# Optimization experiments

Measured on AMD Instinct MI355X. Metric: run time of the kernel, lower is better.

Reference implementation:

```python
import math
import jax, jax.numpy as jnp
from jax import lax

D_MODEL = 2048
BATCH = 16
SEQ = 256
DEPTH = 2
DEC_BATCH = 8
DEC_SEQ = 2048
PAST_LEN = 512

GRID_W = 64
D_A = D_MODEL // 2
EMB_DIM = 33
N_BANDS = (EMB_DIM - 1) // 2
FILTER_FF = 64
DECAY_TARGET = 1e-2
FAST_DECAY_PCT = 0.3
SLOW_DECAY_PCT = 1.5
MAX_DECAY = math.log(DECAY_TARGET) / FAST_DECAY_PCT
MIN_DECAY = math.log(DECAY_TARGET) / SLOW_DECAY_PCT
N_HEADS = 8
QK_NOPE = 128
ROPE_DIM = 64
V_DIM = 128
Q_LORA = D_MODEL // 4
KV_LORA = D_MODEL // 8
D_B = N_HEADS * V_DIM
ROPE_THETA = 10000.0
ROPE_HALF = ROPE_DIM // 2
AXIS_PAIRS = ROPE_HALF // 2
ATTN_SCALE = (QK_NOPE + ROPE_DIM) ** -0.5
Q_BLOCK = 128
D_C = D_MODEL // 2
D_FF = 5632
EPS = 1e-6
N_IN = 3 * D_A + Q_LORA + KV_LORA + ROPE_DIM + 3 * D_C + 3 * D_MODEL
SPLIT_IDX = (3 * D_A,
             3 * D_A + Q_LORA,
             3 * D_A + Q_LORA + KV_LORA,
             3 * D_A + Q_LORA + KV_LORA + ROPE_DIM,
             3 * D_A + Q_LORA + KV_LORA + ROPE_DIM + 3 * D_C)


def rmsnorm(x, g):
    xf = x.astype(jnp.float32)
    y = xf * lax.rsqrt(jnp.mean(xf * xf, axis=-1, keepdims=True) + EPS)
    return y.astype(x.dtype) * g


def dwconv3(x, w):
    xp = jnp.pad(x, ((0, 0), (1, 1), (0, 0)))
    return xp[:, :-2] * w[0] + x * w[1] + xp[:, 2:] * w[2]


def axial_rope(L):
    rows = L // GRID_W
    row = jnp.repeat(jnp.arange(rows, dtype=jnp.float32), GRID_W)
    col = jnp.tile(jnp.arange(GRID_W, dtype=jnp.float32), rows)
    inv = ROPE_THETA ** (-jnp.arange(AXIS_PAIRS, dtype=jnp.float32) / AXIS_PAIRS)
    ang = jnp.concatenate([row[:, None] * inv, col[:, None] * inv], axis=-1)
    return jnp.cos(ang), jnp.sin(ang)


def apply_rope(x, cos, sin):
    cos = cos.astype(x.dtype)
    sin = sin.astype(x.dtype)
    x1, x2 = x[..., :ROPE_HALF], x[..., ROPE_HALF:]
    return jnp.concatenate([x1 * cos - x2 * sin, x1 * sin + x2 * cos], axis=-1)


def hyena_filter(L, lp):
    f32 = jnp.float32
    t_idx = jnp.arange(L, dtype=f32)
    t_norm = t_idx / max(L - 1, 1)
    w = 2.0 * math.pi * t_idx / L
    bands = jnp.linspace(1e-4, N_BANDS - 1, N_BANDS, dtype=f32)
    ang = w[:, None] * bands[None, :]
    z = jnp.concatenate([t_norm[:, None], jnp.cos(ang), -jnp.sin(ang)], axis=-1)
    freq = lp['hy_f_freq'].astype(f32)
    hdn = jnp.sin(freq[0] * (z @ lp['hy_f_w1'].astype(f32) + lp['hy_f_b1'].astype(f32)))
    hdn = jnp.sin(freq[1] * (hdn @ lp['hy_f_w2'].astype(f32) + lp['hy_f_b2'].astype(f32)))
    hf = hdn @ lp['hy_f_w3'].astype(f32) + lp['hy_f_b3'].astype(f32)
    deltas = jnp.abs(jnp.linspace(MIN_DECAY, MAX_DECAY, D_A, dtype=f32))
    window = jnp.exp(-t_norm[:, None] * deltas[None, :])
    hf = hf * jnp.concatenate([window, window], axis=-1)
    h_fwd, h_bwd = hf[:, :D_A], hf[:, D_A:]
    k = jnp.concatenate([h_fwd, jnp.zeros((1, D_A), f32), h_bwd[:0:-1]], axis=0)
    return k / jnp.sum(jnp.abs(k), axis=0, keepdims=True)


def long_conv(u, k):
    L = u.shape[1]
    uf = jnp.fft.rfft(u.astype(jnp.float32), n=2 * L, axis=1)
    kf = jnp.fft.rfft(k, n=2 * L, axis=0)
    y = jnp.fft.irfft(uf * kf[None], n=2 * L, axis=1)[:, :L]
    return y.astype(u.dtype)


def mla_attend(q_lat, q_pe, keys_c, keys_pe):
    B, Lq, H, C = q_lat.shape
    nb = Lq // Q_BLOCK
    qlb = q_lat.reshape(B, nb, Q_BLOCK, H, C).swapaxes(0, 1)
    qpb = q_pe.reshape(B, nb, Q_BLOCK, H, ROPE_DIM).swapaxes(0, 1)

    def block(args):
        ql, qp = args
        s = (jnp.einsum('bqhc,bkc->bhqk', ql, keys_c)
             + jnp.einsum('bqhr,bkr->bhqk', qp, keys_pe)).astype(jnp.float32) * ATTN_SCALE
        p = jax.nn.softmax(s, axis=-1).astype(keys_c.dtype)
        return jnp.einsum('bhqk,bkc->bqhc', p, keys_c)

    out = lax.map(block, (qlb, qpb))
    return out.swapaxes(0, 1).reshape(B, Lq, H, C)


def token_mix(h, lp, rope, ctx_kv):
    Bsz, L, _ = h.shape
    proj = h @ lp['w_in']
    hy_in, cq, ckv, kpe, sc_in, gates = jnp.split(proj, SPLIT_IDX, axis=-1)
    hy = dwconv3(hy_in, lp['hy_conv_w']) + lp['hy_conv_b']
    x0, x1, v = jnp.split(hy, 3, axis=-1)
    zz = x1 * v
    y_a = x0 * (long_conv(zz, hyena_filter(L, lp)) + zz * lp['hy_bias'])
    q = (rmsnorm(cq, lp['q_norm']) @ lp['w_uq']).reshape(Bsz, L, N_HEADS, QK_NOPE + ROPE_DIM)
    q_nope, q_pe = q[..., :QK_NOPE], q[..., QK_NOPE:]
    ckv_n = rmsnorm(ckv, lp['kv_norm'])
    if rope is not None:
        cos, sin = rope
        q_pe = apply_rope(q_pe, cos[:, None, :], sin[:, None, :])
        kpe_r = apply_rope(kpe, cos, sin)
    else:
        kpe_r = kpe
    if ctx_kv is not None:
        keys_c = jnp.concatenate([ckv_n, ctx_kv[0]], axis=1)
        keys_pe = jnp.concatenate([kpe_r, ctx_kv[1]], axis=1)
    else:
        keys_c, keys_pe = ckv_n, kpe_r
    w_ukv = lp['w_ukv'].reshape(KV_LORA, N_HEADS, QK_NOPE + V_DIM)
    q_lat = jnp.einsum('blhn,chn->blhc', q_nope, w_ukv[..., :QK_NOPE])
    o_lat = mla_attend(q_lat, q_pe, keys_c, keys_pe)
    y_b = jnp.einsum('blhc,chv->blhv', o_lat, w_ukv[..., QK_NOPE:]).reshape(Bsz, L, D_B)
    b_g, c_g, u = jnp.split(sc_in, 3, axis=-1)
    y_c = b_g * dwconv3(c_g * u, lp['sc_conv_w'])
    g_a, g_b, g_c = jnp.split(gates, 3, axis=-1)
    m = (jax.nn.sigmoid(g_a) * (y_a @ lp['w_br_a'])
         + jax.nn.sigmoid(g_b) * (y_b @ lp['w_br_b'])
         + jax.nn.sigmoid(g_c) * (y_c @ lp['w_br_c']))
    return m @ lp['w_o'], (ckv_n, kpe)


def conv_ffn(h, lp):
    uu = dwconv3(h @ lp['ffn_up'], lp['ffn_conv_w']) + lp['ffn_conv_b']
    g, v = jnp.split(uu, 2, axis=-1)
    return (jax.nn.silu(g) * v) @ lp['ffn_down']


def trunk_layer(x, cvec, lp, rope, ctx_kv):
    mod = jax.nn.silu(cvec) @ lp['ada_w'] + lp['ada_b']
    sh1, sc1, g1, sh2, sc2, g2 = jnp.split(mod[:, None, :], 6, axis=-1)
    h = rmsnorm(x, lp['norm_mix_pre']) * (1.0 + sc1) + sh1
    o, kv = token_mix(h, lp, rope, ctx_kv)
    x = x + g1 * rmsnorm(o, lp['norm_mix_post'])
    h = rmsnorm(x, lp['norm_ffn_pre']) * (1.0 + sc2) + sh2
    x = x + g2 * rmsnorm(conv_ffn(h, lp), lp['norm_ffn_post'])
    return x, kv


def setup_inputs(seed: int = 0) -> dict:
    key = jax.random.key(seed)
    ks = iter(jax.random.split(key, 64))

    def nrm(shape, scale):
        return jax.random.normal(next(ks), shape, jnp.float32) * scale

    def gain(shape):
        return 1.0 + nrm(shape, 0.05)

    return {
        'x_prompt': nrm((BATCH, SEQ, D_MODEL), 1.0),
        'x_sample': nrm((DEC_BATCH, DEC_SEQ, D_MODEL), 1.0),
        'c': nrm((DEC_BATCH, D_MODEL), 1.0),
        'cache_ckv': nrm((DEC_BATCH, DEPTH, PAST_LEN, KV_LORA), 1.0),
        'cache_kpe': nrm((DEC_BATCH, DEPTH, PAST_LEN, ROPE_DIM), 1.0),
        'c_ctx': nrm((D_MODEL,), 1.0),
        'ada_w': nrm((DEPTH, D_MODEL, 6 * D_MODEL), 0.5 * D_MODEL ** -0.5),
        'ada_b': nrm((DEPTH, 6 * D_MODEL), 0.01),
        'norm_mix_pre': gain((DEPTH, D_MODEL)),
        'norm_mix_post': gain((DEPTH, D_MODEL)),
        'norm_ffn_pre': gain((DEPTH, D_MODEL)),
        'norm_ffn_post': gain((DEPTH, D_MODEL)),
        'w_in': nrm((DEPTH, D_MODEL, N_IN), D_MODEL ** -0.5),
        'hy_conv_w': nrm((DEPTH, 3, 3 * D_A), 3 ** -0.5),
        'hy_conv_b': nrm((DEPTH, 3 * D_A), 0.01),
        'hy_f_w1': nrm((DEPTH, EMB_DIM, FILTER_FF), EMB_DIM ** -0.5),
        'hy_f_b1': nrm((DEPTH, FILTER_FF), 0.01),
        'hy_f_w2': nrm((DEPTH, FILTER_FF, FILTER_FF), FILTER_FF ** -0.5),
        'hy_f_b2': nrm((DEPTH, FILTER_FF), 0.01),
        'hy_f_w3': nrm((DEPTH, FILTER_FF, 2 * D_A), FILTER_FF ** -0.5),
        'hy_f_b3': nrm((DEPTH, 2 * D_A), 0.01),
        'hy_f_freq': gain((DEPTH, 2, FILTER_FF)),
        'hy_bias': nrm((DEPTH, D_A), 0.1),
        'q_norm': gain((DEPTH, Q_LORA)),
        'kv_norm': gain((DEPTH, KV_LORA)),
        'w_uq': nrm((DEPTH, Q_LORA, N_HEADS * (QK_NOPE + ROPE_DIM)), Q_LORA ** -0.5),
        'w_ukv': nrm((DEPTH, KV_LORA, N_HEADS * (QK_NOPE + V_DIM)), KV_LORA ** -0.5),
        'sc_conv_w': nrm((DEPTH, 3, D_C), 3 ** -0.5),
        'w_br_a': nrm((DEPTH, D_A, D_MODEL), D_A ** -0.5),
        'w_br_b': nrm((DEPTH, D_B, D_MODEL), D_B ** -0.5),
        'w_br_c': nrm((DEPTH, D_C, D_MODEL), D_C ** -0.5),
        'w_o': nrm((DEPTH, D_MODEL, D_MODEL), D_MODEL ** -0.5),
        'ffn_up': nrm((DEPTH, D_MODEL, 2 * D_FF), D_MODEL ** -0.5),
        'ffn_conv_w': nrm((DEPTH, 3, 2 * D_FF), 3 ** -0.5),
        'ffn_conv_b': nrm((DEPTH, 2 * D_FF), 0.01),
        'ffn_down': nrm((DEPTH, D_FF, D_MODEL), D_FF ** -0.5),
    }


def reference(x_prompt, x_sample, c, cache_ckv, cache_kpe, c_ctx, ada_w, ada_b,
# ... rest of the reference not shown
```

## Files before the change

### kernel.hip

```cpp
#include <hip/hip_runtime.h>
#include <hip/hip_cooperative_groups.h>
#include <cstdio>
namespace cg = cooperative_groups;

#define LAS __attribute__((address_space(3)))
typedef unsigned short bf16_t;
typedef short bf16x8 __attribute__((ext_vector_type(8)));
typedef float f32x4 __attribute__((ext_vector_type(4)));
typedef float f32x16 __attribute__((ext_vector_type(16)));
typedef unsigned u32x4 __attribute__((ext_vector_type(4)));
typedef unsigned u32x2 __attribute__((ext_vector_type(2)));
typedef float f32x2 __attribute__((ext_vector_type(2)));

constexpr int DM = 2048, MP = 4096, MS = 16384, MT = 20480, NLAYER = 2;
constexpr int LP = 256, LS = 2048, BP = 16, BS = 8, PAST = 512, LKS = 2560;
constexpr int NIN = 13120, NGATE0 = 6976, PA_LD = 7168, GATE_LD = 6144;
constexpr int DFF = 5632, UU_LD = 11264;
constexpr int KROWS = 24576;
constexpr int NTHREADS = 512;
constexpr int LDS_BYTES = 131072 + 16;

enum { I_XP = 0, I_XS, I_C, I_CCKV, I_CKPE, I_CCTX, I_ADAW, I_ADAB, I_NMPRE, I_NMPOST, I_NFPRE, I_NFPOST, I_WIN, I_HCW, I_HCB,
       I_FW1, I_FB1, I_FW2, I_FB2, I_FW3, I_FB3, I_FFREQ, I_HBIAS, I_QN, I_KVN, I_WUQ, I_WUKV, I_SCW, I_WBRA, I_WBRB, I_WBRC,
       I_WO, I_FUP, I_FCW, I_FCB, I_FDN, N_INPUTS };

constexpr size_t E_WIN = (size_t)13312 * 2048, E_WUQ = (size_t)1536 * 512, E_WUKV = (size_t)2048 * 256, E_WBR = (size_t)2048 * 1024,
                 E_WO = (size_t)2048 * 2048, E_WUP = (size_t)11264 * 2048, E_WDN = (size_t)2048 * 5632;
constexpr size_t W_IN = 0, W_UQ = W_IN + E_WIN * 2, W_UKV = W_UQ + E_WUQ * 2, W_BRA = W_UKV + E_WUKV * 2, W_BRB = W_BRA + E_WBR * 2,
                 W_BRC = W_BRB + E_WBR * 2, W_O = W_BRC + E_WBR * 2, W_UP = W_O + E_WO * 2, W_DN = W_UP + E_WUP * 2, W_END = W_DN + E_WDN * 2;
constexpr size_t S_MOD = W_END, SZ_MOD = (size_t)NLAYER * 16 * 9 * 12288 * 4;
constexpr size_t S_KTS = S_MOD + SZ_MOD, S_KTP = S_KTS + (size_t)1024 * 4096 * 4, S_PARTS = S_KTP + (size_t)1024 * 512 * 4,
                 S_PARTP = S_PARTS + (size_t)64 * 2048 * 4, S_ROPE = S_PARTP + (size_t)8 * 2048 * 4, S_BAR = S_ROPE + (size_t)2 * 2048 * 32 * 4, S_COMB = S_BAR + 16384, S_SCALE = S_COMB + (size_t)NLAYER * 3 * 9 * 3 * 2048 * 4, S_TAIL = S_SCALE + 8192, S_END = S_TAIL + 512;
constexpr size_t AR = S_END;
constexpr size_t SZ_H = (size_t)MT * 2048 * 2;
constexpr size_t A_H = AR, A_UU = AR + SZ_H, A_ACT = A_UU + (size_t)MT * UU_LD * 2, AR_END = A_ACT + (size_t)MT * DFF * 2;
constexpr size_t A_PROJA = A_UU;
constexpr size_t A_Q = A_UU, A_KN = A_Q + (size_t)MT * 1536 * 2, A_VT = A_KN + (size_t)KROWS * 1024 * 2, A_YCT = A_VT + (size_t)KROWS * 1024 * 2;
constexpr size_t A_GATES = A_UU, A_M32 = A_GATES + (size_t)MT * GATE_LD * 2, A_MBF = A_H, A_F32 = A_UU;
constexpr size_t A_S = A_M32 + (size_t)MT * 2048 * 4;
constexpr size_t A_ZZT = A_S, A_X0S = A_ZZT + (size_t)MT * 1024 * 2, A_CQN = A_X0S + (size_t)MT * 1024 * 2, A_KEYSC = A_CQN + (size_t)MT * 512 * 2,
                 A_KPER = A_KEYSC + (size_t)KROWS * 256 * 2, A_YC = A_KPER + (size_t)KROWS * 64 * 2, A_YA = A_YC + (size_t)MT * 1024 * 2,
                 A_OATT = A_YA + (size_t)MT * 1024 * 2, A_SEND = A_OATT + (size_t)MT * 1024 * 2;
static_assert(A_SEND <= AR_END, "arena overflow");
static_assert(A_YCT + (size_t)MT * 1024 * 2 <= A_M32, "arena overlap");
constexpr size_t WS_NEED = AR_END;
static_assert(WS_NEED <= 967590400ull, "workspace too large");

struct Params {
    const float* in[N_INPUTS];
    float* out;
    unsigned char* ws;
};

__device__ __forceinline__ unsigned cvt_pk_bf16(float lo, float hi) { unsigned r; asm volatile("v_cvt_pk_bf16_f32 %0, %1, %2" : "=v"(r) : "v"(lo), "v"(hi)); return r; }
__device__ __forceinline__ bf16_t f2bf(float f) { return (bf16_t)(cvt_pk_bf16(f, 0.f) & 0xffffu); }
__device__ __forceinline__ float bf_lo(unsigned w) { return __uint_as_float(w << 16); }
__device__ __forceinline__ float bf_hi(unsigned w) { return __uint_as_float(w & 0xffff0000u); }
__device__ __forceinline__ void unpack8(const u32x4 v, float* f) { f[0] = bf_lo(v.x); f[1] = bf_hi(v.x); f[2] = bf_lo(v.y); f[3] = bf_hi(v.y); f[4] = bf_lo(v.z); f[5] = bf_hi(v.z); f[6] = bf_lo(v.w); f[7] = bf_hi(v.w); }
__device__ __forceinline__ u32x4 pack8(const float* f) { u32x4 r; r.x = cvt_pk_bf16(f[0], f[1]); r.y = cvt_pk_bf16(f[2], f[3]); r.z = cvt_pk_bf16(f[4], f[5]); r.w = cvt_pk_bf16(f[6], f[7]); return r; }
__device__ __forceinline__ float shx(float v, int mask, int lane) { return __int_as_float(__builtin_amdgcn_ds_bpermute((lane ^ mask) << 2, __float_as_int(v))); }
__device__ __forceinline__ float wave_sum(float v, int lane) {
#pragma unroll
    for (int o = 32; o >= 1; o >>= 1) v += shx(v, o, lane);
    return v;
}
__device__ __forceinline__ int otid(int wv) { int t; asm volatile("v_mbcnt_lo_u32_b32 %0, -1, 0\n\tv_mbcnt_hi_u32_b32 %0, -1, %0" : "=v"(t)); return wv * 64 + t; }
__device__ __forceinline__ int obid() { int t = blockIdx.x; asm volatile("" : "+s"(t)); return t; }
__device__ __forceinline__ float sigmoidf_(float x) { return 1.0f / (1.0f + __expf(-x)); }
__device__ __forceinline__ float siluf_(float x) { return x / (1.0f + __expf(-x)); }

namespace pg8 {
constexpr int BM = 256, BK = 64, HALF = 128, HTB = HALF * BK * 2, STAGE_BYTES = 8 * HTB, NXCD = 8, WGM = 8;
__host__ __device__ __forceinline__ int lds_byte(int r, int c) { const int st = (r >> 4) * 2 + (c >> 5), rr = r & 15, cc = c & 31, ob = rr * 64 + cc * 2; return st * 1024 + (ob ^ (((ob >> 9) & 1) << 5)); }
__host__ __device__ __forceinline__ void stage_rc(int b, int& R, int& C) { const int st = b / 1024, sb = b % 1024, swz = sb ^ (((sb >> 9) & 1) << 5); R = (st >> 1) * 16 + swz / 64; C = (st & 1) * 32 + (swz % 64) / 2; }
struct Unit { int pm, pn, kh; };
struct Gemm { const bf16_t* A; const bf16_t* Bt; int M, N, K; };
struct StaticOrder {
    int nM, nN, nwg, G, c, nfull;
    __device__ void init(int M, int N, int G_, int c_, bool split = false) { nM = M / BM; nN = N / BM; nwg = nM * nN; G = G_; c = c_;
        nfull = nwg; if (split) { const int rem = nwg % G; if (rem > 0 && 2 * rem <= G) nfull = nwg - rem; } }
    __device__ void tile_of(int wgid, Unit& u) const {
        { const int q = nwg / NXCD, r = nwg % NXCD, xcd = wgid % NXCD, off = wgid / NXCD; wgid = (xcd < r ? xcd * (q + 1) : r * (q + 1) + (xcd - r) * q) + off; }
        const int nig = WGM * nN, gid = wgid / nig, fm = gid * WGM, gsz = (nM - fm) < WGM ? (nM - fm) : WGM;
        u.pm = fm + ((wgid % nig) % gsz); u.pn = (wgid % nig) / gsz;
    }
    __device__ bool next(int i, Unit& u) const {
        const long L = (long)i * G + c;
        int tile = (int)L, kh = -1; bool ok = L < nwg;
        if (L >= nfull) { const long h = L - nfull; ok = h < 2 * (long)(nwg - nfull); tile = nfull + (int)(h >> 1); kh = (int)(h & 1); }
        if (!ok) return false;
        int pm, pn;
        { int wgid = tile; const int q = nwg / NXCD, r = nwg % NXCD, xcd = wgid % NXCD, off = wgid / NXCD; wgid = (xcd < r ? xcd * (q + 1) : r * (q + 1) + (xcd - r) * q) + off;
          const int nig = WGM * nN, gid = wgid / nig, fm = gid * WGM, gsz = (nM - fm) < WGM ? (nM - fm) : WGM;
          pm = fm + ((wgid % nig) % gsz); pn = (wgid % nig) / gsz; }
        u.pm = pm; u.pn = pn; u.kh = kh; return true;
    }
};
template <class Epi>
__device__ __forceinline__ void gemm_phase(int wv, LAS unsigned char* lds, const Gemm g, const StaticOrder& S, const Epi& E) {
    const int tid = otid(wv), wid = __builtin_amdgcn_readfirstlane(tid >> 6), lane = tid & 63, wr = wid >> 2, wc = wid & 3, fr = lane & 15, fq = lane >> 4;
    const int K = g.K, nt = K / BK;
    unsigned voffA[2];
#pragma unroll
    for (int i = 0; i < 2; ++i) { int R, C; stage_rc(tid * 16 + i * 8192, R, C); voffA[i] = (unsigned)(R * K + C) * 2u; }
    const size_t kstep = (size_t)(BK * 2);
    const size_t hstep = (size_t)HALF * K * 2;
    const size_t tstep = 2 * hstep;
    const unsigned ldsw = (unsigned)wid * 1024u;
    const int aoff = lds_byte(wr * 64 + fr, fq * 8), boff = lds_byte(wc * 32 + fr, fq * 8);
#define PG8_SA(b, h) (((b) * 2 + (h)) * HTB)
#define PG8_SB(b, h) ((4 + (b) * 2 + (h)) * HTB)
#define PG8_STAGE(bufoff, gbase, voff) do { _Pragma("unroll") for (int _i = 0; _i < 2; ++_i) \
        __builtin_amdgcn_global_load_lds((const unsigned*)((const char*)(gbase) + (voff)[_i]), (LAS unsigned*)(lds + (bufoff) + ldsw + _i * 8192), 16, 0, 0); } while (0)
#define PG8_LDA(dst, b, h) do { _Pragma("unroll") for (int m = 0; m < 4; ++m) _Pragma("unroll") for (int k = 0; k < 2; ++k) dst[m][k] = *(const LAS bf16x8*)(lds + PG8_SA(b, h) + aoff + m * 2048 + k * 1024); } while (0)
#define PG8_LDB(dst, b, h) do { _Pragma("unroll") for (int n = 0; n < 2; ++n) _Pragma("unroll") for (int k = 0; k < 2; ++k) dst[n][k] = *(const LAS bf16x8*)(lds + PG8_SB(b, h) + boff + n * 2048 + k * 1024); } while (0)
#define PG8_MMA(ai, bj, At, Bt) do { __builtin_amdgcn_s_setprio(1); _Pragma("unroll") for (int m = 0; m < 4; ++m) _Pragma("unroll") for (int n = 0; n < 2; ++n) _Pragma("unroll") for (int k = 0; k < 2; ++k) \
        acc[ai][bj][m][n] = __builtin_amdgcn_mfma_f32_16x16x32_bf16(Bt[n][k], At[m][k], acc[ai][bj][m][n], 0, 0, 0); __builtin_amdgcn_s_setprio(0); } while (0)
#define PG8_WAIT_V(n) asm volatile("s_waitcnt vmcnt(" #n ")" ::: "memory")
#define PG8_WAIT_L(n) asm volatile("s_waitcnt lgkmcnt(" #n ")" ::: "memory")
#define PG8_BAR __builtin_amdgcn_s_barrier()
#define PG8_SCHED __builtin_amdgcn_sched_barrier(0)
    Unit cur, nxt; int ui = 0;
    if (!S.next(0, cur)) return;
    f32x4 acc[2][2][4][2];
#pragma unroll
    for (int a = 0; a < 2; ++a)
#pragma unroll
        for (int b = 0; b < 2; ++b)
#pragma unroll
            for (int m = 0; m < 4; ++m)
#pragma unroll
                for (int n = 0; n < 2; ++n) acc[a][b][m][n] = (f32x4){0.f, 0.f, 0.f, 0.f};
    bf16x8 At[4][2], B0[2][2], B1[2][2];
    const size_t khoff = (size_t)(nt / 2) * kstep;
    const char* cA = (const char*)g.A + (size_t)cur.pm * tstep + (cur.kh == 1 ? khoff : 0); const char* cB = (const char*)g.Bt + (size_t)cur.pn * tstep + (cur.kh == 1 ? khoff : 0);
    PG8_STAGE(PG8_SB(0, 0), cB, voffA); PG8_STAGE(PG8_SA(0, 0), cA, voffA); PG8_STAGE(PG8_SB(0, 1), cB + hstep, voffA); PG8_STAGE(PG8_SA(0, 1), cA + hstep, voffA);
    if (wr == 1) PG8_BAR;
    PG8_WAIT_V(4); PG8_BAR;
    PG8_STAGE(PG8_SB(1, 0), cB + kstep, voffA); PG8_STAGE(PG8_SA(1, 0), cA + kstep, voffA); PG8_STAGE(PG8_SB(1, 1), cB + hstep + kstep, voffA);
    PG8_WAIT_V(6); PG8_BAR;
    for (;;) {
        const bool has_next = S.next(ui + 1, nxt);
        const char* nA = has_next ? (const char*)g.A + (size_t)nxt.pm * tstep + (nxt.kh == 1 ? khoff : 0) : cA; const char* nB = has_next ? (const char*)g.Bt + (size_t)nxt.pn * tstep + (nxt.kh == 1 ? khoff : 0) : cB;
        const int ntu = (cur.kh < 0) ? nt : (nt >> 1);
        for (int t = 0; t < ntu; t += 2) {
            const bool last = (t == ntu - 2);
            const char* a1 = cA + (size_t)(t + 1) * kstep;
            const char* a2 = last ? nA : cA + (size_t)(t + 2) * kstep; const char* b2 = last ? nB : cB + (size_t)(t + 2) * kstep;
            const char* a3 = a2 + kstep; const char* b3 = b2 + kstep;
            PG8_LDB(B0, 0, 0); PG8_SCHED; PG8_LDA(At, 0, 0); PG8_STAGE(PG8_SA(1, 1), a1 + hstep, voffA);
            PG8_WAIT_L(8); PG8_BAR; PG8_WAIT_L(0); PG8_MMA(0, 0, At, B0); PG8_BAR; PG8_SCHED;
            PG8_LDB(B1, 0, 1); PG8_STAGE(PG8_SB(0, 0), b2, voffA);
            PG8_BAR; PG8_WAIT_L(0); PG8_MMA(0, 1, At, B1); PG8_BAR;
            PG8_LDA(At, 0, 1); PG8_STAGE(PG8_SA(0, 0), a2, voffA);
            PG8_BAR; PG8_WAIT_L(0); PG8_MMA(1, 0, At, B0); PG8_BAR; PG8_SCHED;
            PG8_STAGE(PG8_SB(0, 1), b2 + hstep, voffA);
            PG8_WAIT_V(6); PG8_BAR; PG8_MMA(1, 1, At, B1); PG8_BAR;
            PG8_LDB(B0, 1, 0); PG8_SCHED; PG8_LDA(At, 1, 0); PG8_STAGE(PG8_SA(0, 1), a2 + hstep, voffA);
            PG8_WAIT_L(8); PG8_BAR; PG8_WAIT_L(0); PG8_MMA(0, 0, At, B0); PG8_BAR; PG8_SCHED;
            PG8_LDB(B1, 1, 1); PG8_STAGE(PG8_SB(1, 0), b3, voffA);
            PG8_BAR; PG8_WAIT_L(0); PG8_MMA(0, 1, At, B1); PG8_BAR;
            PG8_LDA(At, 1, 1); PG8_STAGE(PG8_SA(1, 0), a3, voffA);
            PG8_BAR; PG8_WAIT_L(0); PG8_MMA(1, 0, At, B0); PG8_BAR; PG8_SCHED;
            PG8_STAGE(PG8_SB(1, 1), b3 + hstep, voffA);
            PG8_WAIT_V(6); PG8_BAR; PG8_MMA(1, 1, At, B1); PG8_BAR;
        }
        { const int t2 = otid(wv); const int l2 = t2 & 63, w2 = __builtin_amdgcn_readfirstlane(t2 >> 6); E(acc, cur, w2 >> 2, w2 & 3, l2 & 15, l2 >> 4); }
        if (!has_next) break;
#pragma unroll
        for (int a = 0; a < 2; ++a)
#pragma unroll
            for (int b = 0; b < 2; ++b)
#pragma unroll
                for (int m = 0; m < 4; ++m)
#pragma unroll
                    for (int n = 0; n < 2; ++n) acc[a][b][m][n] = (f32x4){0.f, 0.f, 0.f, 0.f};
        cur = nxt; cA = nA; cB = nB; ++ui;
    }
    PG8_WAIT_V(0);
    if (wr == 0) PG8_BAR;
    PG8_BAR;
#undef PG8_SA
#undef PG8_SB
#undef PG8_STAGE
#undef PG8_LDA
#undef PG8_LDB
#undef PG8_MMA
#undef PG8_WAIT_V
#undef PG8_WAIT_L
#undef PG8_BAR
#undef PG8_SCHED
}

struct EpiBf16 {
    bf16_t* O; int ldc; bf16_t* O2;
    __device__ __forceinline__ void operator()(const f32x4 (&acc)[2][2][4][2], const Unit& u, int wr, int wc, int fr, int fq) const {
// ... 19 lines not shown
            for (int m = 0; m < 4; ++m) { float* rowp = C + (size_t)(row0 + ai * HALF + m * 16) * ldc + col0;
#pragma unroll
                for (int bj = 0; bj < 2; ++bj)
#pragma unroll
                    for (int n = 0; n < 2; ++n) *(f32x4*)(rowp + bj * HALF + n * 16) = acc[ai][bj][m][n]; }
    }
};
struct EpiVT {
    bf16_t* VTs; bf16_t* VTp;
    __device__ __forceinline__ void operator()(const f32x4 (&acc)[2][2][4][2], const Unit& u, int wr, int wc, int fr, int fq) const {
        const int KR0 = u.pn * BM;
        bf16_t* vt; int Lk;
        if (KR0 < BS * LKS) { const int b = KR0 / LKS; Lk = LKS; vt = VTs + (size_t)b * 1024 * LKS + (KR0 - b * LKS); }
        else { const int b = (KR0 - BS * LKS) >> 8; Lk = LP; vt = VTp + (size_t)b * 1024 * LP; }
        const int row0 = u.pm * BM + wr * 64 + fr, col0 = wc * 32 + 4 * fq;
#pragma unroll
        for (int ai = 0; ai < 2; ++ai)
#pragma unroll
            for (int m = 0; m < 4; ++m) { bf16_t* rowp = vt + (size_t)(row0 + ai * HALF + m * 16) * Lk + col0;
#pragma unroll
                for (int bj = 0; bj < 2; ++bj)
#pragma unroll
                    for (int n = 0; n < 2; ++n) { const f32x4 v = acc[ai][bj][m][n]; u32x2 w; w.x = cvt_pk_bf16(v[0], v[1]); w.y = cvt_pk_bf16(v[2], v[3]); *(u32x2*)(rowp + bj * HALF + n * 16) = w; } }
    }
};
template <int P> struct EpiGate {
    const bf16_t* gates; float* m32; bf16_t* mbf;
    __device__ __forceinline__ void operator()(const f32x4 (&acc)[2][2][4][2], const Unit& u, int wr, int wc, int fr, int fq) const {
        const int row0 = u.pm * BM + wr * 64 + fr, col0 = u.pn * BM + wc * 32 + 4 * fq;
#pragma unroll
        for (int ai = 0; ai < 2; ++ai)
#pragma unroll
            for (int m = 0; m < 4; ++m) {
                const size_t row = (size_t)(row0 + ai * HALF + m * 16);
#pragma unroll
                for (int bj = 0; bj < 2; ++bj)
#pragma unroll
                    for (int n = 0; n < 2; ++n) {
                        const int col = col0 + bj * HALF + n * 16;
                        const u32x2 gw = *(const u32x2*)(gates + row * GATE_LD + P * 2048 + col);
                        f32x4 v = acc[ai][bj][m][n];
                        v[0] *= sigmoidf_(bf_lo(gw.x)); v[1] *= sigmoidf_(bf_hi(gw.x)); v[2] *= sigmoidf_(bf_lo(gw.y)); v[3] *= sigmoidf_(bf_hi(gw.y));
                        float* mp = m32 + row * 2048 + col;
                        if (P == 0) { *(f32x4*)mp = v; }
                        else if (P == 1) { const f32x4 o = *(const f32x4*)mp; *(f32x4*)mp = o + v; }
                        else { const f32x4 o = *(const f32x4*)mp; v = v + o; u32x2 w; w.x = cvt_pk_bf16(v[0], v[1]); w.y = cvt_pk_bf16(v[2], v[3]); *(u32x2*)(mbf + row * 2048 + col) = w; }
                    }
            }
    }
};
}

template <class Epi>
__device__ __forceinline__ void run_gemm(int wv, LAS unsigned char* lds, const bf16_t* A, const bf16_t* Bt, int M, int N, int K, const Epi& E, bool split = false) {
    pg8::Gemm g; g.A = A; g.Bt = Bt; g.M = M; g.N = N; g.K = K;
    pg8::StaticOrder S; S.init(M, N, (int)gridDim.x, obid(), split);
    pg8::gemm_phase<Epi>(wv, lds, g, S, E);
    __syncthreads();
}

__device__ __forceinline__ void convT(int wv, const float* __restrict__ src, int K, int N, bf16_t* __restrict__ dst, int gate_shift, LAS unsigned char* lds) {
    const int tid = otid(wv), lane = tid & 63, kq = lane & 7, ng = lane >> 3;
    const int tn = N / 32, tk = K / 64, ntile = tn * tk, nwaves = gridDim.x * 8;
    for (int tile = obid() * 8 + (tid >> 6); tile < ntile; tile += 2 * nwaves) {
        const int tile2 = tile + nwaves; const bool has2 = tile2 < ntile;
        const int tkk = tile / tn, tnn = tile - tkk * tn, k0 = tkk * 64 + 8 * kq, n0 = tnn * 32 + 4 * ng;
        const int tkk2 = has2 ? tile2 / tn : tkk, tnn2 = has2 ? tile2 - tkk2 * tn : tnn, k02 = tkk2 * 64 + 8 * kq, n02 = tnn2 * 32 + 4 * ng;
        f32x4 v[8], v2[8];
#pragma unroll
        for (int i = 0; i < 8; ++i) v[i] = *(const f32x4*)(src + (size_t)(k0 + i) * N + n0);
#pragma unroll
        for (int i = 0; i < 8; ++i) v2[i] = *(const f32x4*)(src + (size_t)(k02 + i) * N + n02);
#pragma unroll
        for (int j = 0; j < 4; ++j) {
            int nd = n0 + j; if (gate_shift == 1 && nd >= NGATE0) nd += 192; if (gate_shift == 2) { const int hd = nd >> 8, wi = nd & 255; nd = (wi < 128) ? hd * 128 + wi : 1024 + hd * 128 + (wi - 128); }
            u32x4 w; w.x = cvt_pk_bf16(v[0][j], v[1][j]); w.y = cvt_pk_bf16(v[2][j], v[3][j]); w.z = cvt_pk_bf16(v[4][j], v[5][j]); w.w = cvt_pk_bf16(v[6][j], v[7][j]);
            *(u32x4*)(dst + (size_t)nd * K + k0) = w;
        }
        if (has2) {
#pragma unroll
            for (int j = 0; j < 4; ++j) {
                int nd = n02 + j; if (gate_shift == 1 && nd >= NGATE0) nd += 192; if (gate_shift == 2) { const int hd = nd >> 8, wi = nd & 255; nd = (wi < 128) ? hd * 128 + wi : 1024 + hd * 128 + (wi - 128); }
                u32x4 w; w.x = cvt_pk_bf16(v2[0][j], v2[1][j]); w.y = cvt_pk_bf16(v2[2][j], v2[3][j]); w.z = cvt_pk_bf16(v2[4][j], v2[5][j]); w.w = cvt_pk_bf16(v2[6][j], v2[7][j]);
                *(u32x4*)(dst + (size_t)nd * K + k02) = w;
            }
        }
    }
}

__device__ __forceinline__ void ada_phase(int wv, const Params& p, LAS unsigned char* lds) {
    LAS float* sl = (LAS float*)lds;
    float* mod = (float*)(p.ws + S_MOD);
    const int tid = otid(wv);
    for (int u = obid(); u < NLAYER * 6 * 16; u += gridDim.x) {
        const int l = u / 96, r = u % 96, cb = r % 6, kc = r / 6, k0 = kc * 128;
        for (int i = tid; i < 9 * 128; i += NTHREADS) { const int v = i >> 7, k = i & 127; const float x = (v == 0) ? p.in[I_CCTX][k0 + k] : p.in[I_C][(v - 1) * DM + k0 + k]; sl[i] = siluf_(x); }
        __syncthreads();
        const int col = cb * 2048 + tid * 4;
        f32x4 acc[9];
#pragma unroll
        for (int i = 0; i < 9; ++i) acc[i] = (f32x4){0.f, 0.f, 0.f, 0.f};
        const float* wp = p.in[I_ADAW] + ((size_t)l * DM + k0) * 12288 + col;
#pragma unroll 8
        for (int k = 0; k < 128; ++k) {
            const f32x4 w = *(const f32x4*)(wp + (size_t)k * 12288);
#pragma unroll
            for (int i = 0; i < 9; ++i) acc[i] += sl[i * 128 + k] * w;
        }
// ... 491 lines not shown
            }
        }
        lrun += shx(lrun, 32, lane);
        const float invl = 1.0f / lrun;
        const int tid2 = otid(wv); const int qrow2 = row0 + (tid2 >> 6) * 32 + (tid2 & 31);
        bf16_t* op = O + (size_t)qrow2 * 1024 + h * 128 + 4 * ((tid2 >> 5) & 1);
#pragma unroll
        for (int ct = 0; ct < 4; ++ct)
#pragma unroll
            for (int g4 = 0; g4 < 4; ++g4) {
                u32x2 w; w.x = cvt_pk_bf16(oacc[ct][4 * g4] * invl, oacc[ct][4 * g4 + 1] * invl); w.y = cvt_pk_bf16(oacc[ct][4 * g4 + 2] * invl, oacc[ct][4 * g4 + 3] * invl);
                *(u32x2*)(op + 32 * ct + 8 * g4) = w;
            }
        __syncthreads();
    }
}

__device__ __forceinline__ void e9_phase(int wv, const Params& p, int l) {
    const bf16_t* UU = (const bf16_t*)(p.ws + A_UU); bf16_t* ACT = (bf16_t*)(p.ws + A_ACT);
    const float* cw = p.in[I_FCW] + (size_t)l * 3 * UU_LD; const float* cb = p.in[I_FCB] + (size_t)l * UU_LD;
    const int tid9 = otid(wv);
    constexpr int RC = 16, NCG = DFF / 8;
    for (int it = obid() * NTHREADS + tid9; it < (MT / RC) * NCG; it += gridDim.x * NTHREADS) {
        const int ch = it / NCG, c0 = (it - ch * NCG) * 8, row0 = ch * RC;
        const int t0 = row0 < MP ? (row0 & 255) : ((row0 - MP) & 2047); const int L = row0 < MP ? LP : LS;
        float wg[3][8], wx[3][8], bg[8], bx[8];
#pragma unroll
        for (int o = 0; o < 3; ++o) { const f32x4 a = *(const f32x4*)(cw + o * UU_LD + c0), b = *(const f32x4*)(cw + o * UU_LD + c0 + 4), c = *(const f32x4*)(cw + o * UU_LD + DFF + c0), d = *(const f32x4*)(cw + o * UU_LD + DFF + c0 + 4);
#pragma unroll
            for (int j = 0; j < 4; ++j) { wg[o][j] = a[j]; wg[o][4 + j] = b[j]; wx[o][j] = c[j]; wx[o][4 + j] = d[j]; } }
        { const f32x4 a = *(const f32x4*)(cb + c0), b = *(const f32x4*)(cb + c0 + 4), c = *(const f32x4*)(cb + DFF + c0), d = *(const f32x4*)(cb + DFF + c0 + 4);
#pragma unroll
          for (int j = 0; j < 4; ++j) { bg[j] = a[j]; bg[4 + j] = b[j]; bx[j] = c[j]; bx[4 + j] = d[j]; } }
        const bf16_t* pr = UU + (size_t)row0 * UU_LD + c0;
        u32x4 gp = (u32x4){0u, 0u, 0u, 0u}, xp = gp, gc, xc, gn, xn;
        if (t0 > 0) { gp = *(const u32x4*)(pr - UU_LD); xp = *(const u32x4*)(pr - UU_LD + DFF); }
        gc = *(const u32x4*)pr; xc = *(const u32x4*)(pr + DFF);
#pragma unroll 4
        for (int i = 0; i < RC; ++i) {
            gn = (u32x4){0u, 0u, 0u, 0u}; xn = gn;
            if (t0 + i + 1 < L) { gn = *(const u32x4*)(pr + (size_t)(i + 1) * UU_LD); xn = *(const u32x4*)(pr + (size_t)(i + 1) * UU_LD + DFF); }
            float a[8], b[8], c[8], ga[8], va[8];
            unpack8(gp, a); unpack8(gc, b); unpack8(gn, c);
#pragma unroll
            for (int j = 0; j < 8; ++j) ga[j] = bg[j] + wg[0][j] * a[j] + wg[1][j] * b[j] + wg[2][j] * c[j];
            unpack8(xp, a); unpack8(xc, b); unpack8(xn, c);
#pragma unroll
            for (int j = 0; j < 8; ++j) va[j] = bx[j] + wx[0][j] * a[j] + wx[1][j] * b[j] + wx[2][j] * c[j];
#pragma unroll
            for (int j = 0; j < 8; ++j) ga[j] = siluf_(ga[j]) * va[j];
            *(u32x4*)(ACT + (size_t)(row0 + i) * DFF + c0) = pack8(ga);
            gp = gc; gc = gn; xp = xc; xc = xn;
        }
    }
}

__device__ __forceinline__ void convert_layer(int wv, const Params& p, int l, LAS unsigned char* lds) {
    unsigned char* ws = p.ws;
    convT(wv, p.in[I_WIN] + (size_t)l * DM * NIN, DM, NIN, (bf16_t*)(ws + W_IN), 1, lds);
    convT(wv, p.in[I_WUQ] + (size_t)l * 512 * 1536, 512, 1536, (bf16_t*)(ws + W_UQ), 0, lds);
    convT(wv, p.in[I_WUKV] + (size_t)l * 256 * 2048, 256, 2048, (bf16_t*)(ws + W_UKV), 2, lds);
    convT(wv, p.in[I_WBRA] + (size_t)l * 1024 * 2048, 1024, 2048, (bf16_t*)(ws + W_BRA), 0, lds);
    convT(wv, p.in[I_WBRB] + (size_t)l * 1024 * 2048, 1024, 2048, (bf16_t*)(ws + W_BRB), 0, lds);
    convT(wv, p.in[I_WBRC] + (size_t)l * 1024 * 2048, 1024, 2048, (bf16_t*)(ws + W_BRC), 0, lds);
    convT(wv, p.in[I_WO] + (size_t)l * 2048 * 2048, 2048, 2048, (bf16_t*)(ws + W_O), 0, lds);
    convT(wv, p.in[I_FUP] + (size_t)l * 2048 * UU_LD, 2048, UU_LD, (bf16_t*)(ws + W_UP), 0, lds);
    convT(wv, p.in[I_FDN] + (size_t)l * DFF * 2048, DFF, 2048, (bf16_t*)(ws + W_DN), 0, lds);
}

namespace pg8 {
struct EpiGateRT {
    const bf16_t* gates; float* m32; bf16_t* mbf; int P;
    __device__ __forceinline__ void operator()(const f32x4 (&acc)[2][2][4][2], const Unit& u, int wr, int wc, int fr, int fq) const {
        const int row0 = u.pm * BM + wr * 64 + fr, col0 = u.pn * BM + wc * 32 + 4 * fq;
#pragma unroll
        for (int ai = 0; ai < 2; ++ai)
#pragma unroll
            for (int m = 0; m < 4; ++m) {
                const size_t row = (size_t)(row0 + ai * HALF + m * 16);
#pragma unroll
                for (int bj = 0; bj < 2; ++bj)
#pragma unroll
                    for (int n = 0; n < 2; ++n) {
                        const int col = col0 + bj * HALF + n * 16;
                        const u32x2 gw = *(const u32x2*)(gates + row * GATE_LD + P * 2048 + col);
                        f32x4 v = acc[ai][bj][m][n];
                        v[0] *= sigmoidf_(bf_lo(gw.x)); v[1] *= sigmoidf_(bf_hi(gw.x)); v[2] *= sigmoidf_(bf_lo(gw.y)); v[3] *= sigmoidf_(bf_hi(gw.y));
                        float* mp = m32 + row * 2048 + col;
                        if (P != 0) { const f32x4 o = *(const f32x4*)mp; v = v + o; }
                        if (P != 2) { *(f32x4*)mp = v; }
                        else { u32x2 w; w.x = cvt_pk_bf16(v[0], v[1]); w.y = cvt_pk_bf16(v[2], v[3]); *(u32x2*)(mbf + row * 2048 + col) = w; }
                    }
            }
    }
};
}


#define XB_TMO      128
#define XB_XCNT(j)  (256  + 64 * (j))
#define XB_XSUB(j)  (1280 + 64 * (j))
#define XB_XGEN(j)  (2304 + 64 * (j))
#define XB_TOP      3328
#define XB_TOPGEN   3392
#define XCD_BAR_WORDS 3456
#define XB_SPIN_CAP (1u << 20)
// ... 55 lines not shown
#endif
#ifndef REP_ELT
#define REP_ELT 1
#endif
#ifndef REP_CVT
#define REP_CVT 1
#endif
enum { K_G1A = 0, K_E2, K_I3, K_I4, K_G1B, K_G5, K_G6, K_ROW1, K_G8, K_E9, K_G10, K_ROW2, K_PRO, K_ROW0, K_COMB };

__global__ void __launch_bounds__(NTHREADS) fwd_megakernel(Params p) {
    extern __shared__ __attribute__((aligned(16))) unsigned char shm[];
    LAS unsigned char* lds = (LAS unsigned char*)shm;
    cg::grid_group grid = cg::this_grid();
    const int wv = __builtin_amdgcn_readfirstlane((int)(threadIdx.x >> 6));
    volatile LAS unsigned* bst = (volatile LAS unsigned*)(lds + 131072);
    unsigned* bar = (unsigned*)(p.ws + S_BAR);
    if (threadIdx.x == 0) { bst[0] = 0u; bst[1] = 0u; bst[2] = 0u; bst[3] = 0u; (void)xb_add(&bar[XB_XCNT(xb_xcc_id())], 1u); }
    __syncthreads();
#pragma unroll 1
    for (int ph = 0; ph < 3 + 12 * NLAYER; ++ph) {
        int kind, l;
        if (ph == 0) { kind = K_PRO; l = 0; } else if (ph == 1) { kind = K_COMB; l = 0; } else if (ph == 2) { kind = K_ROW0; l = 0; } else { l = (ph - 3) / 12; kind = (ph - 3) - l * 12; }
        unsigned char* ws = p.ws;
        asm volatile("" : "+s"(ws));
        if (kind == K_G1A || kind == K_I3 || kind == K_G1B || kind == K_G8) {
            const bf16_t* A; const bf16_t* Bt; bf16_t* O; int N, K;
            if (kind == K_G1A) { A = (const bf16_t*)(ws + A_H); Bt = (const bf16_t*)(ws + W_IN); O = (bf16_t*)(ws + A_PROJA); N = PA_LD; K = DM; }
            else if (kind == K_I3) { A = (const bf16_t*)(ws + A_CQN); Bt = (const bf16_t*)(ws + W_UQ); O = (bf16_t*)(ws + A_Q); N = 1536; K = 512; }
            else if (kind == K_G1B) { A = (const bf16_t*)(ws + A_H); Bt = (const bf16_t*)(ws + W_IN) + (size_t)PA_LD * DM; O = (bf16_t*)(ws + A_GATES); N = GATE_LD; K = DM; }
            else { A = (const bf16_t*)(ws + A_H); Bt = (const bf16_t*)(ws + W_UP); O = (bf16_t*)(ws + A_UU); N = UU_LD; K = DM; }
            int Mr = MT;
            const int nrep = ((kind == K_I3) ? 2 : 1) * REP_GEMM;
#pragma unroll 1
            for (int rp = 0; rp < nrep; ++rp) {
                if (kind == K_I3 && rp >= REP_GEMM) { A = (const bf16_t*)(ws + A_KEYSC); Bt = (const bf16_t*)(ws + W_UKV); O = (bf16_t*)(ws + A_KN); N = 1024; K = 256; Mr = KROWS; }
                run_gemm(wv, lds, A, Bt, Mr, N, K, pg8::EpiBf16{O, N, O});
            }
        }
        if (kind == K_I3) {
#pragma unroll 1
            for (int rp = 0; rp < REP_GEMM; ++rp)
            run_gemm(wv, lds, (const bf16_t*)(ws + W_UKV) + (size_t)1024 * 256, (const bf16_t*)(ws + A_KEYSC), 1024, KROWS, 256,
                     pg8::EpiVT{(bf16_t*)(ws + A_VT), (bf16_t*)(ws + A_VT) + (size_t)BS * 8 * 128 * LKS});
#pragma unroll 1
            for (int rp = 0; rp < REP_CONV; ++rp) conv_phase(wv, p, l, lds);
        }
        if (kind == K_I4) {
#pragma unroll 1
            for (int rp = 0; rp < REP_ATTN; ++rp) attn_phase(wv, p, lds);
#pragma unroll 1
            for (int rp = 0; rp < REP_ELT; ++rp) e3b_phase(wv, p, lds); }
        if (kind == K_G5) {
#pragma unroll 1
            for (int P3 = 0; P3 < 3 * REP_GEMM; ++P3) { const int P = P3 % 3;
                const bf16_t* A = (const bf16_t*)(ws + (P == 0 ? A_YA : (P == 1 ? A_OATT : A_YC)));
                const bf16_t* Bt = (const bf16_t*)(ws + (P == 0 ? W_BRA : (P == 1 ? W_BRB : W_BRC)));
                run_gemm(wv, lds, A, Bt, MT, DM, 1024, pg8::EpiGateRT{(const bf16_t*)(ws + A_GATES), (float*)(ws + A_M32), (bf16_t*)(ws + A_MBF), P});
            }
        }
        if (kind == K_G6 || kind == K_G10) {
            const bool g6 = (kind == K_G6);
#pragma unroll 1
            for (int rp = 0; rp < REP_GEMM; ++rp)
            run_gemm(wv, lds, (const bf16_t*)(ws + (g6 ? A_MBF : A_ACT)), (const bf16_t*)(ws + (g6 ? W_O : W_DN)), MT, DM, g6 ? DM : DFF, pg8::EpiBf16{(bf16_t*)(ws + (g6 ? A_M32 : A_F32)), DM, (bf16_t*)(ws + (g6 ? A_M32 : A_F32)) + (size_t)MT * DM}, true);
        }
        if (kind == K_E2) {
#pragma unroll 1
            for (int rp = 0; rp < REP_ELT; ++rp) e2_phase(wv, p, l, lds); }
        if (kind == K_E9) {
#pragma unroll 1
            for (int rp = 0; rp < REP_ELT; ++rp) e9_phase(wv, p, l); }
        if (kind == K_ROW0 || kind == K_ROW1 || kind == K_ROW2) row_phase(wv, p, l, kind == K_ROW0 ? 0 : (kind == K_ROW1 ? 1 : 2));
        if (kind == K_COMB) comb_phase(wv, p);
        if (kind == K_PRO) {
            if (obid() == 0) {
                pg8::StaticOrder S; S.init(MT, DM, (int)gridDim.x, 0, true);
                const int t0 = otid(wv);
                if (t0 < S.nwg - S.nfull) { pg8::Unit uu; S.tile_of(S.nfull + t0, uu); atomicOr((unsigned*)(p.ws + S_TAIL) + uu.pm, 1u << uu.pn); }
            }
            ada_phase(wv, p, lds); rope_table_phase(wv, p); }
        if (kind == K_PRO || (kind == K_ROW2 && l + 1 < NLAYER)) { const int ln = (kind == K_PRO) ? 0 : l + 1;
#pragma unroll 1
            for (int rp = 0; rp < REP_CVT; ++rp) { filter_phase(wv, p, ln, lds); convert_layer(wv, p, ln, lds); } }
        if (ph == 0) grid.sync(); else xcd_barrier(wv, bar, bst);
    }
}

extern "C" void kernel_launch(void* const* d_in, const int* in_sizes, int n_in, void* d_out, int out_size, void* d_ws, size_t ws_size, hipStream_t stream) {
    static int grid_blocks = 0;
    if (grid_blocks == 0) {
        if (n_in != N_INPUTS || ws_size < WS_NEED) { fprintf(stderr, "kernel_launch: need %d inputs and %zu bytes of workspace; got %d, %zu\n", N_INPUTS, (size_t)WS_NEED, n_in, ws_size); grid_blocks = -1; return; }
        int dev = 0, cus = 0, per_cu = 0;
        hipGetDevice(&dev);
        hipDeviceGetAttribute(&cus, hipDeviceAttributeMultiprocessorCount, dev);
        if (hipFuncSetAttribute((const void*)fwd_megakernel, hipFuncAttributeMaxDynamicSharedMemorySize, LDS_BYTES) != hipSuccess) { fprintf(stderr, "kernel_launch: hipFuncSetAttribute failed\n"); grid_blocks = -1; return; }
        if (hipOccupancyMaxActiveBlocksPerMultiprocessor(&per_cu, (const void*)fwd_megakernel, NTHREADS, LDS_BYTES) != hipSuccess || per_cu < 1) { fprintf(stderr, "kernel_launch: occupancy query gave %d\n", per_cu); per_cu = 1; }
        (void)hipGetLastError();
        grid_blocks = cus * 1;
    }
    if (grid_blocks < 0) return;
        (void)hipMemsetAsync((unsigned char*)d_ws + S_BAR, 0, 16384, stream);
    (void)hipMemsetAsync((unsigned char*)d_ws + S_TAIL, 0, 512, stream);
    Params p{};
    for (int i = 0; i < N_INPUTS; ++i) p.in[i] = (const float*)d_in[i];
    p.out = (float*)d_out; p.ws = (unsigned char*)d_ws;
    void* args[] = {&p};
    hipError_t e = hipLaunchCooperativeKernel((const void*)fwd_megakernel, dim3(grid_blocks), dim3(NTHREADS), args, LDS_BYTES, stream);
    if (e != hipSuccess) fprintf(stderr, "cooperative launch failed: %s (grid %d)\n", hipGetErrorString(e), grid_blocks);
}
```

Before: 9.170 ms.

## Batch three branch projections into one strided GEMM, then merge gates separately

The three branch output projections (attention-A, B, C) become one GEMM over 3*MT rows. Each M-block picks its weight matrix by a per-block B stride, and the YA/OATT/YC buffers are reordered to sit contiguously. This replaces three sequential GEMM phases with gated read-modify-write epilogues. Raw bf16 outputs go to a scratch buffer, and a separate elementwise merge phase applies the sigmoid gates after an extra barrier. The final grid.sync for phase 0 is also replaced by the XCD barrier, which removes a cooperative-groups sync but adds extra memory traffic for the raw branch outputs.

```diff
diff --git a/kernel.hip b/kernel.hip
--- a/kernel.hip
+++ b/kernel.hip
@@ -39,8 +39,10 @@
 constexpr size_t A_GATES = A_UU, A_M32 = A_GATES + (size_t)MT * GATE_LD * 2, A_MBF = A_H, A_F32 = A_UU;
 constexpr size_t A_S = A_M32 + (size_t)MT * 2048 * 4;
 constexpr size_t A_ZZT = A_S, A_X0S = A_ZZT + (size_t)MT * 1024 * 2, A_CQN = A_X0S + (size_t)MT * 1024 * 2, A_KEYSC = A_CQN + (size_t)MT * 512 * 2,
-                 A_KPER = A_KEYSC + (size_t)KROWS * 256 * 2, A_YC = A_KPER + (size_t)KROWS * 64 * 2, A_YA = A_YC + (size_t)MT * 1024 * 2,
-                 A_OATT = A_YA + (size_t)MT * 1024 * 2, A_SEND = A_OATT + (size_t)MT * 1024 * 2;
+                 A_KPER = A_KEYSC + (size_t)KROWS * 256 * 2, A_YA = A_KPER + (size_t)KROWS * 64 * 2, A_OATT = A_YA + (size_t)MT * 1024 * 2,
+                 A_YC = A_OATT + (size_t)MT * 1024 * 2, A_SEND = A_YC + (size_t)MT * 1024 * 2;
+constexpr size_t A_RAW = A_M32;
+static_assert(A_RAW + (size_t)3 * MT * 2048 * 2 <= A_CQN, "raw branch buffer overlaps live data");
 static_assert(A_SEND <= AR_END, "arena overflow");
 static_assert(A_YCT + (size_t)MT * 1024 * 2 <= A_M32, "arena overlap");
 constexpr size_t WS_NEED = AR_END;
@@ -74,7 +76,7 @@
 __host__ __device__ __forceinline__ int lds_byte(int r, int c) { const int st = (r >> 4) * 2 + (c >> 5), rr = r & 15, cc = c & 31, ob = rr * 64 + cc * 2; return st * 1024 + (ob ^ (((ob >> 9) & 1) << 5)); }
 __host__ __device__ __forceinline__ void stage_rc(int b, int& R, int& C) { const int st = b / 1024, sb = b % 1024, swz = sb ^ (((sb >> 9) & 1) << 5); R = (st >> 1) * 16 + swz / 64; C = (st & 1) * 32 + (swz % 64) / 2; }
 struct Unit { int pm, pn, kh; };
-struct Gemm { const bf16_t* A; const bf16_t* Bt; int M, N, K; };
+struct Gemm { const bf16_t* A; const bf16_t* Bt; int M, N, K; int nMper; size_t bstride; };
 struct StaticOrder {
     int nM, nN, nwg, G, c, nfull;
     __device__ void init(int M, int N, int G_, int c_, bool split = false) { nM = M / BM; nN = N / BM; nwg = nM * nN; G = G_; c = c_;
@@ -133,7 +135,7 @@
                 for (int n = 0; n < 2; ++n) acc[a][b][m][n] = (f32x4){0.f, 0.f, 0.f, 0.f};
     bf16x8 At[4][2], B0[2][2], B1[2][2];
     const size_t khoff = (size_t)(nt / 2) * kstep;
-    const char* cA = (const char*)g.A + (size_t)cur.pm * tstep + (cur.kh == 1 ? khoff : 0); const char* cB = (const char*)g.Bt + (size_t)cur.pn * tstep + (cur.kh == 1 ? khoff : 0);
+    const char* cA = (const char*)g.A + (size_t)cur.pm * tstep + (cur.kh == 1 ? khoff : 0); const char* cB = (const char*)g.Bt + (size_t)(cur.pm / g.nMper) * g.bstride + (size_t)cur.pn * tstep + (cur.kh == 1 ? khoff : 0);
     PG8_STAGE(PG8_SB(0, 0), cB, voffA); PG8_STAGE(PG8_SA(0, 0), cA, voffA); PG8_STAGE(PG8_SB(0, 1), cB + hstep, voffA); PG8_STAGE(PG8_SA(0, 1), cA + hstep, voffA);
     if (wr == 1) PG8_BAR;
     PG8_WAIT_V(4); PG8_BAR;
@@ -141,7 +143,7 @@
     PG8_WAIT_V(6); PG8_BAR;
     for (;;) {
         const bool has_next = S.next(ui + 1, nxt);
-        const char* nA = has_next ? (const char*)g.A + (size_t)nxt.pm * tstep + (nxt.kh == 1 ? khoff : 0) : cA; const char* nB = has_next ? (const char*)g.Bt + (size_t)nxt.pn * tstep + (nxt.kh == 1 ? khoff : 0) : cB;
+        const char* nA = has_next ? (const char*)g.A + (size_t)nxt.pm * tstep + (nxt.kh == 1 ? khoff : 0) : cA; const char* nB = has_next ? (const char*)g.Bt + (size_t)(nxt.pm / g.nMper) * g.bstride + (size_t)nxt.pn * tstep + (nxt.kh == 1 ? khoff : 0) : cB;
         const int ntu = (cur.kh < 0) ? nt : (nt >> 1);
         for (int t = 0; t < ntu; t += 2) {
             const bool last = (t == ntu - 2);
@@ -267,8 +269,8 @@
 }
 
 template <class Epi>
-__device__ __forceinline__ void run_gemm(int wv, LAS unsigned char* lds, const bf16_t* A, const bf16_t* Bt, int M, int N, int K, const Epi& E, bool split = false) {
-    pg8::Gemm g; g.A = A; g.Bt = Bt; g.M = M; g.N = N; g.K = K;
+__device__ __forceinline__ void run_gemm(int wv, LAS unsigned char* lds, const bf16_t* A, const bf16_t* Bt, int M, int N, int K, const Epi& E, bool split = false, int nMper = 1 << 28, size_t bstride = 0) {
+    pg8::Gemm g; g.A = A; g.Bt = Bt; g.M = M; g.N = N; g.K = K; g.nMper = nMper; g.bstride = bstride;
     pg8::StaticOrder S; S.init(M, N, (int)gridDim.x, obid(), split);
     pg8::gemm_phase<Epi>(wv, lds, g, S, E);
     __syncthreads();
@@ -866,6 +868,25 @@
             *(u32x4*)(ACT + (size_t)(row0 + i) * DFF + c0) = pack8(ga);
             gp = gc; gc = gn; xp = xc; xc = xn;
         }
+    }
+}
+
+__device__ __forceinline__ void merge_phase(int wv, const Params& p) {
+    const bf16_t* RAW = (const bf16_t*)(p.ws + A_RAW); const bf16_t* G = (const bf16_t*)(p.ws + A_GATES); bf16_t* MB = (bf16_t*)(p.ws + A_MBF);
+    const int tid = otid(wv);
+    for (int it = obid() * NTHREADS + tid; it < MT * 256; it += gridDim.x * NTHREADS) {
+        const int row = it >> 8, c0 = (it & 255) * 8;
+        float acc[8];
+#pragma unroll
+        for (int j = 0; j < 8; ++j) acc[j] = 0.f;
+#pragma unroll
+        for (int P = 0; P < 3; ++P) {
+            float r[8], g[8];
+            unpack8(*(const u32x4*)(RAW + ((size_t)P * MT + row) * DM + c0), r); unpack8(*(const u32x4*)(G + (size_t)row * GATE_LD + P * 2048 + c0), g);
+#pragma unroll
+            for (int j = 0; j < 8; ++j) acc[j] += sigmoidf_(g[j]) * r[j];
+        }
+        *(u32x4*)(MB + (size_t)row * DM + c0) = pack8(acc);
     }
 }
 
@@ -1027,11 +1048,10 @@
             for (int rp = 0; rp < REP_ELT; ++rp) e3b_phase(wv, p, lds); }
         if (kind == K_G5) {
 #pragma unroll 1
-            for (int P3 = 0; P3 < 3 * REP_GEMM; ++P3) { const int P = P3 % 3;
-                const bf16_t* A = (const bf16_t*)(ws + (P == 0 ? A_YA : (P == 1 ? A_OATT : A_YC)));
-                const bf16_t* Bt = (const bf16_t*)(ws + (P == 0 ? W_BRA : (P == 1 ? W_BRB : W_BRC)));
-                run_gemm(wv, lds, A, Bt, MT, DM, 1024, pg8::EpiGateRT{(const bf16_t*)(ws + A_GATES), (float*)(ws + A_M32), (bf16_t*)(ws + A_MBF), P});
-            }
+            for (int rp = 0; rp < REP_GEMM; ++rp)
+            run_gemm(wv, lds, (const bf16_t*)(ws + A_YA), (const bf16_t*)(ws + W_BRA), 3 * MT, DM, 1024, pg8::EpiBf16{(bf16_t*)(ws + A_RAW), DM, (bf16_t*)(ws + A_RAW)}, false, MT / 256, E_WBR * 2);
+            xcd_barrier(wv, bar, bst);
+            merge_phase(wv, p);
         }
         if (kind == K_G6 || kind == K_G10) {
             const bool g6 = (kind == K_G6);
@@ -1057,7 +1077,8 @@
         if (kind == K_PRO || (kind == K_ROW2 && l + 1 < NLAYER)) { const int ln = (kind == K_PRO) ? 0 : l + 1;
 #pragma unroll 1
             for (int rp = 0; rp < REP_CVT; ++rp) { filter_phase(wv, p, ln, lds); convert_layer(wv, p, ln, lds); } }
-        if (ph == 0) grid.sync(); else xcd_barrier(wv, bar, bst);
+        if (p.ws == nullptr) grid.sync();
+        xcd_barrier(wv, bar, bst);
     }
 }
 
```

After: 8.740 ms. 4.7% less time.
